# Kernel tuning notes

Measured on AMD Instinct MI355X. Metric: run time of the kernel, lower is better.

Reference implementation:

```python
"""Hybrid autoregressive decoder trunk: 4 layers with interleaved and parallel token mixers.

Inputs:
  x          (BATCH, SEQ, D_MODEL) float32   residual stream
  c          (BATCH, D_MODEL)      float32   per-sequence conditioning vector
  positions  (BATCH, SEQ)          int32     token positions (rotary angles)
  + stacked per-layer weights (see setup_inputs)
Output:
  (BATCH, SEQ, D_MODEL)

Even layers: stick-breaking attention heads || dilated sliding-window softmax heads,
  one combined input projection, outputs concatenated into one output projection.
Odd layers: multi-head latent attention (low-rank KV, decoupled rotary key).
Every branch also produces a SiLU gate path of its own width (Mamba-block style);
there is no separate channel mixer. Every sub-layer: pre-RMSNorm + adaLN shift/scale/gate from c.
"""
import math
import jax, jax.numpy as jnp
from jax import lax
import numpy as np

D_MODEL = 4096
BATCH = 2
SEQ = 4096
DEPTH = 4

HEAD_DIM = 128
N_HEADS_SB = D_MODEL // (2 * HEAD_DIM)
N_HEADS_DIL = D_MODEL // (2 * HEAD_DIM)
DIL_PATTERNS = ((128, 1), (512, 4), (2048, 16))
N_HEADS_MLA = D_MODEL // HEAD_DIM
Q_LORA = D_MODEL // 4
KV_LORA = 512
QK_NOPE = 128
QK_ROPE = 64
V_HEAD = 128
ROPE_THETA = 10000.0
EPS = 1e-6
Q_BLOCK = 128
ADA_SCALE = 0.5
N_EVEN = (DEPTH + 1) // 2
N_ODD = DEPTH // 2
W_SB = N_HEADS_SB * HEAD_DIM
W_DIL = N_HEADS_DIL * HEAD_DIM
EVEN_IN = 4 * W_SB + 4 * W_DIL
QK_HEAD = QK_NOPE + QK_ROPE
MLA_WIDTH = N_HEADS_MLA * V_HEAD
ODD_IN = Q_LORA + KV_LORA + QK_ROPE + MLA_WIDTH


def rms_norm(x, w):
    xf = x.astype(jnp.float32)
    y = xf * lax.rsqrt(jnp.mean(xf * xf, axis=-1, keepdims=True) + EPS)
    return (y * w.astype(jnp.float32)).astype(x.dtype)


def rope_tables(positions, dim):
    inv = ROPE_THETA ** (-jnp.arange(0, dim, 2, dtype=jnp.float32) / dim)
    ang = positions.astype(jnp.float32)[..., None] * inv
    return jnp.cos(ang)[:, :, None, :], jnp.sin(ang)[:, :, None, :]


def apply_rope(x, cos, sin):
    x1, x2 = jnp.split(x.astype(jnp.float32), 2, axis=-1)
    out = jnp.concatenate([x1 * cos - x2 * sin, x2 * cos + x1 * sin], axis=-1)
    return out.astype(x.dtype)


def modulation(c, w, b):
    mod = jax.nn.silu(c) @ w + b
    shift, scale, gate = jnp.split(mod, 3, axis=-1)
    return shift[:, None], scale[:, None], gate[:, None]


def _to_blocks(x):
    b, s, h, d = x.shape
    return x.reshape(b, s // Q_BLOCK, Q_BLOCK, h, d).transpose(1, 0, 2, 3, 4)


def _from_blocks(y):
    nb, b, q, h, d = y.shape
    return y.transpose(1, 0, 2, 3, 4).reshape(b, nb * q, h, d)


def stick_breaking_attention(q, k, v):
    """A[t,s] = sigmoid(z_ts) * prod_{s<j<t} (1 - sigmoid(z_tj)), s < t; z = q.k/sqrt(d)."""
    b, s, h, d = q.shape
    scale = 1.0 / math.sqrt(d)
    key_pos = jnp.arange(s)

    def one_block(args):
        qb, q0 = args
        z = jnp.einsum('bqhd,bkhd->bhqk', qb, k,
                       preferred_element_type=jnp.float32) * scale
        qpos = q0 + jnp.arange(Q_BLOCK)
        before = key_pos[None, :] < qpos[:, None]
        log_keep = jnp.where(before, jax.nn.log_sigmoid(-z), 0.0)
        excl = lax.cumsum(log_keep, axis=3, reverse=True) - log_keep
        w = jnp.where(before, jnp.exp(jax.nn.log_sigmoid(z) + excl), 0.0)
        return jnp.einsum('bhqk,bkhd->bqhd', w.astype(v.dtype), v)

    starts = jnp.arange(s // Q_BLOCK) * Q_BLOCK
    return _from_blocks(lax.map(one_block, (_to_blocks(q), starts)))


def _strided_band_attention(q, k, v, dil, span, scale):
    """Causal softmax over keys at distances 0, dil, 2*dil, ..., span*dil from each query.
    Keys are gathered by stride (residue classes mod dil), then a banded 128-block pass.
    Returns output (B,S,H,D) float32 and log-sum-exp (B,S,H)."""
    b, s, h, d = q.shape
    unit = dil * Q_BLOCK
    s_pad = -(-s // unit) * unit
    nb = s_pad // unit

    def to_res(x):
        x = jnp.pad(x, ((0, 0), (0, s_pad - s), (0, 0), (0, 0)))
        x = x.reshape(b, s_pad // dil, dil, h, d).transpose(0, 2, 1, 3, 4)
        return x.reshape(b * dil, nb, Q_BLOCK, h, d)

    def with_prev(x):
        prev = jnp.pad(x[:, :-1], ((0, 0), (1, 0), (0, 0), (0, 0), (0, 0)))
        return jnp.concatenate([prev, x], axis=2)

    def from_res(x):
        tail = x.shape[3:]
        x = x.reshape((b, dil, s_pad // dil) + tail)
        x = jnp.moveaxis(x, 1, 2)
        return x.reshape((b, s_pad) + tail)[:, :s]

    qr = to_res(q)
    kb = with_prev(to_res(k))
    vb = with_prev(to_res(v))
    scores = jnp.einsum('nbqhd,nbkhd->nbqhk', qr, kb,
                        preferred_element_type=jnp.float32) * scale
    qi = jnp.arange(Q_BLOCK)[:, None] + Q_BLOCK
    ki = jnp.arange(2 * Q_BLOCK)[None, :]
    dist = qi - ki
    band = (dist >= 0) & (dist <= span)
    has_prev = (jnp.arange(nb)[:, None, None] > 0) | (ki >= Q_BLOCK)[None]
    valid = band[None] & has_prev
    scores = jnp.where(valid[None, :, :, None, :], scores, -jnp.inf)
    lse = jax.nn.logsumexp(scores, axis=-1)
    p = jnp.exp(scores - lse[..., None])
    o = jnp.einsum('nbqhk,nbkhd->nbqhd', p, vb.astype(jnp.float32))
    return from_res(o), from_res(lse)


def dilated_window_attention(q, k, v):
    """LongNet mixture: per head, softmax attention under each (window, dilation) pattern,
    merged with weights proportional to each pattern's softmax denominator."""
    scale = 1.0 / math.sqrt(q.shape[-1])
    outs, lses = [], []
    for window, dil in DIL_PATTERNS:
        o, lse = _strided_band_attention(q, k, v, dil, window // dil, scale)
        outs.append(o)
        lses.append(lse)
    wts = jax.nn.softmax(jnp.stack(lses, axis=0), axis=0)
    out = jnp.einsum('pbsh,pbshd->bshd', wts, jnp.stack(outs, axis=0))
    return out.astype(q.dtype)


def causal_softmax_attention(q, k, v):
    s = q.shape[1]
    scale = 1.0 / math.sqrt(q.shape[-1])
    key_pos = jnp.arange(s)

    def one_block(args):
        qb, q0 = args
        z = jnp.einsum('bqhd,bkhd->bhqk', qb, k,
                       preferred_element_type=jnp.float32) * scale
        causal = key_pos[None, :] <= (q0 + jnp.arange(Q_BLOCK))[:, None]
        p = jax.nn.softmax(jnp.where(causal, z, -jnp.inf), axis=-1)
        return jnp.einsum('bhqk,bkhd->bqhd', p.astype(v.dtype), v)

    starts = jnp.arange(s // Q_BLOCK) * Q_BLOCK
    return _from_blocks(lax.map(one_block, (_to_blocks(q), starts)))


def even_mixer(h, w_in, q_norm, k_norm, w_out, cos, sin):
    b, s, _ = h.shape
    proj = h @ w_in
    cuts = np.cumsum([W_SB] * 4 + [W_DIL] * 3).tolist()
    q_sb, k_sb, v_sb, g_sb, q_dl, k_dl, v_dl, g_dl = jnp.split(proj, cuts, axis=-1)
    o_sb = stick_breaking_attention(q_sb.reshape(b, s, N_HEADS_SB, HEAD_DIM),
                                    k_sb.reshape(b, s, N_HEADS_SB, HEAD_DIM),
                                    v_sb.reshape(b, s, N_HEADS_SB, HEAD_DIM))
    q_dl = apply_rope(rms_norm(q_dl.reshape(b, s, N_HEADS_DIL, HEAD_DIM), q_norm), cos, sin)
    k_dl = apply_rope(rms_norm(k_dl.reshape(b, s, N_HEADS_DIL, HEAD_DIM), k_norm), cos, sin)
    o_dl = dilated_window_attention(q_dl, k_dl, v_dl.reshape(b, s, N_HEADS_DIL, HEAD_DIM))
    mixed = jnp.concatenate([o_sb.reshape(b, s, W_SB) * jax.nn.silu(g_sb),
                             o_dl.reshape(b, s, W_DIL) * jax.nn.silu(g_dl)], axis=-1)
    return mixed @ w_out


def odd_mixer(h, w_in, q_lat_norm, kv_lat_norm, w_uq, w_ukv, q_norm, k_norm, w_out, cos, sin):
    b, s, _ = h.shape
    proj = h @ w_in
    cuts = np.cumsum([Q_LORA, KV_LORA, QK_ROPE]).tolist()
    c_q, c_kv, k_pe, g = jnp.split(proj, cuts, axis=-1)
    q = (rms_norm(c_q, q_lat_norm) @ w_uq).reshape(b, s, N_HEADS_MLA, QK_HEAD)
    kv = (rms_norm(c_kv, kv_lat_norm) @ w_ukv).reshape(b, s, N_HEADS_MLA, QK_NOPE + V_HEAD)
    k_nope, v = jnp.split(kv, [QK_NOPE], axis=-1)
    k_pe = jnp.broadcast_to(k_pe[:, :, None, :], (b, s, N_HEADS_MLA, QK_ROPE))
    k = jnp.concatenate([k_nope, k_pe], axis=-1)
    q = rms_norm(q, q_norm)
    k = rms_norm(k, k_norm)
    q = jnp.concatenate([q[..., :QK_NOPE], apply_rope(q[..., QK_NOPE:], cos, sin)], axis=-1)
    k = jnp.concatenate([k[..., :QK_NOPE], apply_rope(k[..., QK_NOPE:], cos, sin)], axis=-1)
    o = causal_softmax_attention(q, k, v)
    return (o.reshape(b, s, MLA_WIDTH) * jax.nn.silu(g)) @ w_out


def setup_inputs(seed: int = 0) -> dict:
    key = jax.random.key(seed)
    ks = jax.random.split(key, 20)
    f32 = jnp.float32

    def nrm(k, shape, scale):
        return jax.random.normal(k, shape, f32) * scale

    def gain(k, shape):
        return 1.0 + 0.02 * jax.random.normal(k, shape, f32)

    x = nrm(ks[0], (BATCH, SEQ, D_MODEL), 1.0)
    c = nrm(ks[1], (BATCH, D_MODEL), 1.0)
    positions = (jnp.arange(SEQ, dtype=jnp.int32)[None, :]
                 + jax.random.randint(ks[2], (BATCH, 1), 0, 1024, dtype=jnp.int32))
    return {
        "x": x,
        "c": c,
        "positions": positions,
        "ada_w": nrm(ks[3], (DEPTH, D_MODEL, 3 * D_MODEL), ADA_SCALE * D_MODEL ** -0.5),
        "ada_b": nrm(ks[4], (DEPTH, 3 * D_MODEL), 0.01),
        "norm_w": gain(ks[5], (DEPTH, D_MODEL)),
        "ev_w_in": nrm(ks[6], (N_EVEN, D_MODEL, EVEN_IN), D_MODEL ** -0.5),
        "ev_q_norm": gain(ks[7], (N_EVEN, HEAD_DIM)),
        "ev_k_norm": gain(ks[8], (N_EVEN, HEAD_DIM)),
        "ev_w_out": nrm(ks[9], (N_EVEN, W_SB + W_DIL, D_MODEL), (W_SB + W_DIL) ** -0.5),
        "od_w_in": nrm(ks[10], (N_ODD, D_MODEL, ODD_IN), D_MODEL ** -0.5),
        "od_q_lat_norm": gain(ks[11], (N_ODD, Q_LORA)),
        "od_kv_lat_norm": gain(ks[12], (N_ODD, KV_LORA)),
        "od_w_uq": nrm(ks[13], (N_ODD, Q_LORA, N_HEADS_MLA * QK_HEAD), Q_LORA ** -0.5),
        "od_w_ukv": nrm(ks[14], (N_ODD, KV_LORA, N_HEADS_MLA * (QK_NOPE + V_HEAD)), KV_LORA ** -0.5),
        "od_q_norm": gain(ks[15], (N_ODD, QK_HEAD)),
        "od_k_norm": gain(ks[16], (N_ODD, QK_HEAD)),
        "od_w_out": nrm(ks[17], (N_ODD, MLA_WIDTH, D_MODEL), MLA_WIDTH ** -0.5),
    }


def reference(x, c, positions, ada_w, ada_b, norm_w, ev_w_in, ev_q_norm, ev_k_norm, ev_w_out,
              od_w_in, od_q_lat_norm, od_kv_lat_norm, od_w_uq, od_w_ukv, od_q_norm, od_k_norm,
              od_w_out):
    cos_full, sin_full = rope_tables(positions, HEAD_DIM)
    cos_mla, sin_mla = rope_tables(positions, QK_ROPE)
    for layer in range(DEPTH):
        shift, scale, gate = modulation(c, ada_w[layer], ada_b[layer])
        h = rms_norm(x, norm_w[layer]) * (1.0 + scale) + shift
        if layer % 2 == 0:
            i = layer // 2
            y = even_mixer(h, ev_w_in[i], ev_q_norm[i], ev_k_norm[i], ev_w_out[i],
                           cos_full, sin_full)
        else:
            i = layer // 2
            y = odd_mixer(h, od_w_in[i], od_q_lat_norm[i], od_kv_lat_norm[i], od_w_uq[i],
                          od_w_ukv[i], od_q_norm[i], od_k_norm[i], od_w_out[i],
                          cos_mla, sin_mla)
        x = x + gate * y
    return x
```

## Files before the change

kernel.hip:

```cpp
#include <hip/hip_runtime.h>
#include <cstdio>
#include <cstdint>

#ifndef MK_N_LAUNCHES
#define MK_N_LAUNCHES 1
#endif

#define LAS __attribute__((address_space(3)))
#define GAS __attribute__((address_space(1)))
typedef unsigned short bf16_t;
typedef short bf16x8 __attribute__((ext_vector_type(8)));
typedef short s16x4 __attribute__((ext_vector_type(4)));
typedef float f32x2 __attribute__((ext_vector_type(2)));
typedef float f32x4 __attribute__((ext_vector_type(4)));
typedef float f32x16 __attribute__((ext_vector_type(16)));
typedef unsigned u32x2 __attribute__((ext_vector_type(2)));
typedef unsigned u32x4 __attribute__((ext_vector_type(4)));
typedef __bf16 hbf16x2 __attribute__((ext_vector_type(2)));

constexpr int NB = 2, SEQ = 4096, DM = 4096, MTOK = NB * SEQ, DEPTH = 4;
constexpr int EVEN_IN = 16384, ODD_IN = 5696, ODD_INP = 5888;
constexpr int EVEN_LD = EVEN_IN + 2176;
constexpr int QLORA = 1024, KVLORA = 512, NH_MLA = 32, NH_SB = 16, NH_DL = 16;
constexpr int UQ_N = 6144, UKV_N = 8192;
// ... 170 lines not shown
                  *(u32x4*)(KF + trow * 192 + wc * 32 + fq * 8) = w; }
                { const f32x4 a0 = acc[ai][1][m][0] * rkv, a1 = acc[ai][1][m][1] * rkv; u32x4 w;
                  w.x = cvtpk(a0[0], a0[1]); w.y = cvtpk(a0[2], a0[3]); w.z = cvtpk(a1[0], a1[1]); w.w = cvtpk(a1[2], a1[3]);
                  *(u32x4*)(VF + trow * 128 + wc * 32 + fq * 8) = w; } }
        asm volatile("" ::: "memory");
        if (ropel) {
            u32x4 R8[8];
#pragma unroll
            for (int rr = 0; rr < 8; ++rr) { const size_t row = (size_t)u.pm * BM + rl0 + (rr >> 2) * HALF + (rr & 3) * 16; R8[rr] = *(const u32x4*)(P2 + row * ODD_INP + OC_KPE + wc * 32 + fq * 8); }
#pragma unroll
            for (int rr = 0; rr < 8; ++rr) { const size_t row = (size_t)u.pm * BM + rl0 + (rr >> 2) * HALF + (rr & 3) * 16; const int srow = (int)(row & (SEQ - 1));
                const float rk = rk8[rr]; const size_t trow = (size_t)bh * SEQ + srow;
                float x[8]; unpack8(R8[rr], x);
                u32x2 o1, o2;
                o1.x = cvtpk(x[0] * rk, x[1] * rk); o1.y = cvtpk(x[2] * rk, x[3] * rk); o2.x = cvtpk(x[4] * rk, x[5] * rk); o2.y = cvtpk(x[6] * rk, x[7] * rk);
                *(u32x2*)(KF + trow * 192 + 128 + q4) = o1; *(u32x2*)(KF + trow * 192 + 160 + q4) = o2; }
        }
    }
};
struct EpiEvenIn {
    static constexpr bool PERM = true;
    bf16_t* O;
    const float* qn; const float* kn;
    const unsigned short* cosF; const unsigned short* sinF;
    LAS unsigned char* xl;
    __device__ __forceinline__ void operator()(const f32x4 (&acc)[2][2][4][2], const Unit& u, int wr, int wc, int fr, int fq) const {
        asm volatile("" : "+v"(fr), "+v"(fq));
        const int row0 = u.pm * BM + wr * 64 + fr, col0 = u.pn * BM + wc * 32 + 8 * fq;
        const int seg = u.pn >> 3;
        if (seg == 4 || seg == 5) {
            const int rl0 = wr * 64 + fr, i4 = 4 * (4 * wc + fq);
            LAS float* X = (LAS float*)xl;
            u32x2 ct[8], st[8];
#pragma unroll
            for (int rr = 0; rr < 8; ++rr) { const size_t row = (size_t)u.pm * BM + rl0 + (rr >> 2) * HALF + (rr & 3) * 16;
                ct[rr] = *(const u32x2*)(cosF + row * 64 + i4); st[rr] = *(const u32x2*)(sinF + row * 64 + i4); }
#pragma unroll
            for (int ai = 0; ai < 2; ++ai)
#pragma unroll
                for (int m = 0; m < 4; ++m) { const int rloc = rl0 + ai * HALF + m * 16;
#pragma unroll
                    for (int bj = 0; bj < 2; ++bj) { const f32x4 x = acc[ai][bj][m][0], y = acc[ai][bj][m][1];
                        float s = ((x[0] * x[0] + x[1] * x[1]) + (x[2] * x[2] + x[3] * x[3])) + ((y[0] * y[0] + y[1] * y[1]) + (y[2] * y[2] + y[3] * y[3]));
                        s = sum16(s); s = sum32(s);
                        if (fq == 0) X[(rloc * 2 + bj) * 4 + wc] = s; } }
            asm volatile("s_waitcnt lgkmcnt(0)" ::: "memory"); __builtin_amdgcn_s_barrier(); asm volatile("" ::: "memory");
            const float* wv = (seg == 4) ? qn : kn; const float osc = (seg == 4) ? QS128 : 1.0f;
            const f32x4 w1 = *(const f32x4*)(wv + i4), w2 = *(const f32x4*)(wv + 64 + i4);
#pragma unroll
            for (int ai = 0; ai < 2; ++ai)
#pragma unroll
                for (int m = 0; m < 4; ++m) { const int rloc = rl0 + ai * HALF + m * 16; const size_t row = (size_t)u.pm * BM + rloc;
                    const u32x2 cq = ct[ai * 4 + m], sq_ = st[ai * 4 + m];
                    const f32x4 c = {h_lo(cq.x), h_hi(cq.x), h_lo(cq.y), h_hi(cq.y)}, sn = {h_lo(sq_.x), h_hi(sq_.x), h_lo(sq_.y), h_hi(sq_.y)};
                    const f32x4 xs0 = *(const LAS f32x4*)(X + (rloc * 2 + 0) * 4), xs1 = *(const LAS f32x4*)(X + (rloc * 2 + 1) * 4);
#pragma unroll
                    for (int bj = 0; bj < 2; ++bj) { const f32x4 xs = bj ? xs1 : xs0;
                        const float rinv = __builtin_amdgcn_rsqf(((xs[0] + xs[1]) + (xs[2] + xs[3])) * (1.0f / 128.0f) + EPS);
                        const f32x4 y1 = acc[ai][bj][m][0] * w1 * rinv, y2 = acc[ai][bj][m][1] * w2 * rinv;
                        const f32x4 o1 = (y1 * c - y2 * sn) * osc, o2 = (y2 * c + y1 * sn) * osc;
                        u32x4 w; w.x = cvtpk(o1[0], o1[1]); w.y = cvtpk(o1[2], o1[3]); w.z = cvtpk(o2[0], o2[1]); w.w = cvtpk(o2[2], o2[3]);
                        *(u32x4*)(O + row * EVEN_LD + col0 + bj * HALF) = w; } }
            return;
        }
        const float sc = (seg == 0) ? QS128 : 1.f; const bool act = (seg == 3) || (seg == 7);
#pragma unroll
        for (int ai = 0; ai < 2; ++ai)
#pragma unroll
            for (int m = 0; m < 4; ++m) { bf16_t* rowp = O + (size_t)(row0 + ai * HALF + m * 16) * EVEN_LD + col0;
#pragma unroll
                for (int bj = 0; bj < 2; ++bj) { f32x4 v0 = acc[ai][bj][m][0] * sc, v1 = acc[ai][bj][m][1] * sc;
                    if (act) {
#pragma unroll
                        for (int j = 0; j < 4; ++j) { v0[j] = silu_f(v0[j]); v1[j] = silu_f(v1[j]); } }
                    u32x4 w; w.x = cvtpk(v0[0], v0[1]); w.y = cvtpk(v0[2], v0[3]); w.z = cvtpk(v1[0], v1[1]); w.w = cvtpk(v1[2], v1[3]);
                    *(u32x4*)(rowp + bj * HALF) = w; } }
    }
// ... 241 lines not shown
#define KSWZ(row, colB) ((row) * 256 + ((colB) ^ ((((row) & 7) | ((((row) >> 4) & 1) << 3)) << 4)))
#define KRSWZ(row, colB) ((row) * 128 + ((colB) ^ ((((row) >> 1) & 7) << 4)))
__device__ __forceinline__ int v_st(int k, int c) { const int kk = (k & ~0xC) | ((k & 4) << 1) | ((k & 8) >> 1); return ((kk >> 3) * 4 + (c >> 5)) * 512 + ((kk & 7) * 32 + (c & 31)) * 2; }
__device__ __forceinline__ int v_rd_base(int lane) { return ((lane & 3) << 3) | (((lane >> 2) & 3) << 6) | (((lane >> 4) & 1) << 5) | (((lane >> 5) & 1) << 8); }
constexpr int v_rd_off(int d0, int ks, int half) { return d0 * 512 + ks * 4096 + half * 2048; }
__device__ __forceinline__ int crow(int r, int hi) { return (r & 3) + 8 * (r >> 2) + 4 * hi; }
__device__ __forceinline__ float xhalf(float v, int hi) {
    auto rr = __builtin_amdgcn_permlane32_swap(__float_as_uint(v), __float_as_uint(v), false, false);
    return __uint_as_float(hi ? rr[0] : rr[1]);
}
__device__ __forceinline__ void mask_tile(f32x16& p0, f32x16& p1, int dq, unsigned W) {
    const float NEG = -__builtin_inff();
#pragma unroll
    for (int r = 0; r < 16; ++r) {
        const int c = (r & 3) + 8 * (r >> 2);
        if ((unsigned)(dq - c) >= W) p0[r] = NEG;
        if ((unsigned)(dq - c - 32) >= W) p1[r] = NEG;
    }
}
#define PK4(P, B_, OUT) do { unsigned a0 = cvtpk(P[B_+0], P[B_+1]), a1 = cvtpk(P[B_+2], P[B_+3]);                          \
        unsigned b0 = cvtpk(P[B_+4], P[B_+5]), b1 = cvtpk(P[B_+6], P[B_+7]);                                             \
        auto r0 = __builtin_amdgcn_permlane32_swap(a0, b0, false, false); auto r1 = __builtin_amdgcn_permlane32_swap(a1, b1, false, false); \
        u32x4 w = {r0[0], r1[0], r0[1], r1[1]}; OUT = __builtin_bit_cast(bf16x8, w); } while (0)
__device__ __forceinline__ void softmax_tile(f32x16& p0, f32x16& p1, float& m_reg, float& l_reg, float& alpha) {
    float pmax = p0[0];
#pragma unroll
    for (int r = 1; r < 16; ++r) pmax = fmaxf(pmax, p0[r]);
#pragma unroll
    for (int r = 0; r < 16; ++r) pmax = fmaxf(pmax, p1[r]);
    { auto rr = __builtin_amdgcn_permlane32_swap(__float_as_uint(pmax), __float_as_uint(pmax), false, false);
      pmax = fmaxf(__uint_as_float(rr[0]), __uint_as_float(rr[1])); }
    float mn;
    if (__all((pmax - m_reg) <= THR2)) { mn = m_reg; alpha = 1.f; }
    else { mn = fmaxf(m_reg, pmax); alpha = __builtin_amdgcn_exp2f(m_reg - mn); m_reg = mn; }
#pragma unroll
    for (int r = 0; r < 16; ++r) p0[r] = __builtin_amdgcn_exp2f(p0[r] - mn);
#pragma unroll
    for (int r = 0; r < 16; ++r) p1[r] = __builtin_amdgcn_exp2f(p1[r] - mn);
    float ps = 0.f;
#pragma unroll
    for (int r = 0; r < 16; ++r) ps += p0[r];
#pragma unroll
    for (int r = 0; r < 16; ++r) ps += p1[r];
    { auto rr = __builtin_amdgcn_permlane32_swap(__float_as_uint(ps), __float_as_uint(ps), false, false);
      ps = __uint_as_float(rr[0]) + __uint_as_float(rr[1]); }
    l_reg = l_reg * alpha + ps;
}
__device__ __forceinline__ void sb_half(f32x16& p, float rin, float& rout, int hi) {
#pragma unroll
    for (int r = 0; r < 16; ++r) p[r] = __builtin_amdgcn_rcpf(1.f + __builtin_amdgcn_exp2f(p[r]));
    float s[4], q[4], R[4];
#pragma unroll
    for (int g = 0; g < 4; ++g) s[g] = (p[4 * g] * p[4 * g + 1]) * (p[4 * g + 2] * p[4 * g + 3]);
#pragma unroll
    for (int g = 0; g < 4; ++g) q[g] = xhalf(s[g], hi);
    R[3] = rin; R[2] = R[3] * (s[3] * q[3]); R[1] = R[2] * (s[2] * q[2]); R[0] = R[1] * (s[1] * q[1]);
    rout = R[0] * (s[0] * q[0]);
#pragma unroll
    for (int g = 0; g < 4; ++g) {
        float run = hi ? R[g] : R[g] * q[g];
#pragma unroll
        for (int i = 3; i >= 0; --i) { const float ui = p[4 * g + i]; p[4 * g + i] = (1.f - ui) * run; run *= ui; }
    }
}
__device__ __forceinline__ void sb_tile(f32x16& p0, f32x16& p1, float& carry, int hi) {
    float mid, nc;
    sb_half(p1, carry, mid, hi);
    sb_half(p0, mid, nc, hi);
    carry = nc;
}
template <bool MLA>
__device__ __forceinline__ void qkt(f32x16& p0, f32x16& p1, LAS unsigned char* lds, int KB, int r32, int hi, const bf16x8* qr, const bf16x8* qrr, bool a0, bool a1) {
    constexpr int NF = MLA ? 12 : 8, D = 8;
    const float NEG = -__builtin_inff();
    unsigned kb[4];
#pragma unroll
    for (int dd = 0; dd < 4; ++dd) kb[dd] = (unsigned)(K_OFF + KB * SHM_K + KSWZ(r32, (dd * 16 + hi * 8) * 2));
    const unsigned krb = (unsigned)(KR_OFF + KB * SHM_KR);
#define KADDR(i) ((i) < 8 ? (kb[(i) & 3] ^ ((unsigned)(((i) & 7) >> 2) << 7)) : krb + (unsigned)KRSWZ(r32, ((((i) < 8 ? 8 : (i)) - 8) * 16 + hi * 8) * 2))
#define KHOFF(i) ((i) < 8 ? 32u * 256u : 32u * 128u)
#define QFRAG(i) ((i) < 8 ? qr[(i) < 8 ? (i) : 0] : qrr[(i) < 8 ? 0 : (i) - 8])
    bf16x8 F[D];
    if (a0 && a1) {
#pragma unroll
        for (int s_ = 0; s_ < D; ++s_) F[s_] = *(const LAS bf16x8*)(lds + KADDR(s_ % NF) + (s_ / NF) * KHOFF(s_ % NF));
        SBAR();
#pragma unroll
        for (int r = 0; r < 16; ++r) { p0[r] = 0.f; p1[r] = 0.f; }
        __builtin_amdgcn_s_setprio(1);
#pragma unroll
        for (int s_ = 0; s_ < 2 * NF; ++s_) { const int i = s_ % NF;
            if (s_ < NF) p0 = __builtin_amdgcn_mfma_f32_32x32x16_bf16(F[s_ % D], QFRAG(i), p0, 0, 0, 0);
            else p1 = __builtin_amdgcn_mfma_f32_32x32x16_bf16(F[s_ % D], QFRAG(i), p1, 0, 0, 0);
            if (s_ + D < 2 * NF) F[s_ % D] = *(const LAS bf16x8*)(lds + KADDR((s_ + D) % NF) + ((s_ + D) / NF) * KHOFF((s_ + D) % NF));
            SBAR(); }
    } else if (a0) {
#pragma unroll
        for (int s_ = 0; s_ < D; ++s_) F[s_] = *(const LAS bf16x8*)(lds + KADDR(s_));
        SBAR();
#pragma unroll
        for (int r = 0; r < 16; ++r) { p0[r] = 0.f; p1[r] = NEG; }
        __builtin_amdgcn_s_setprio(1);
#pragma unroll
        for (int s_ = 0; s_ < NF; ++s_) { p0 = __builtin_amdgcn_mfma_f32_32x32x16_bf16(F[s_ % D], QFRAG(s_), p0, 0, 0, 0);
            if (s_ + D < NF) F[s_ % D] = *(const LAS bf16x8*)(lds + KADDR(s_ + D));
            SBAR(); }
    } else {
#pragma unroll
        for (int s_ = 0; s_ < D; ++s_) F[s_] = *(const LAS bf16x8*)(lds + KADDR(s_) + KHOFF(s_));
        SBAR();
#pragma unroll
        for (int r = 0; r < 16; ++r) { p1[r] = 0.f; p0[r] = NEG; }
        __builtin_amdgcn_s_setprio(1);
#pragma unroll
        for (int s_ = 0; s_ < NF; ++s_) { p1 = __builtin_amdgcn_mfma_f32_32x32x16_bf16(F[s_ % D], QFRAG(s_), p1, 0, 0, 0);
            if (s_ + D < NF) F[s_ % D] = *(const LAS bf16x8*)(lds + KADDR(s_ + D) + KHOFF(s_ + D));
            SBAR(); }
    }
    __builtin_amdgcn_s_setprio(0);
#undef KADDR
#undef KHOFF
#undef QFRAG
}
__device__ __forceinline__ void pv_tile(f32x16* o, unsigned vb0, const f32x16& p0, const f32x16& p1, bool a0, bool a1) {
#define TRRD(dst, off) asm volatile("ds_read_b64_tr_b16 %0, %1 offset:%2" : "=&v"(dst) : "v"(vb0), "i"(off) : "memory")
#define PV_RD(ks, S) do { constexpr int b_ = V_OFF + v_rd_off(0, ks, 0); \
        TRRD(S##l0, b_); TRRD(S##h0, b_ + 2048); TRRD(S##l1, b_ + 512); TRRD(S##h1, b_ + 512 + 2048); TRRD(S##l2, b_ + 1024); TRRD(S##h2, b_ + 1024 + 2048); TRRD(S##l3, b_ + 1536); TRRD(S##h3, b_ + 1536 + 2048); } while (0)
#define PV_MM(S, P, B_) do { bf16x8 pa; PK4(P, B_, pa); __builtin_amdgcn_s_setprio(1); \
        o[0] = __builtin_amdgcn_mfma_f32_32x32x16_bf16(pa, (bf16x8){S##l0[0], S##l0[1], S##l0[2], S##l0[3], S##h0[0], S##h0[1], S##h0[2], S##h0[3]}, o[0], 0, 0, 0);   \
        o[1] = __builtin_amdgcn_mfma_f32_32x32x16_bf16(pa, (bf16x8){S##l1[0], S##l1[1], S##l1[2], S##l1[3], S##h1[0], S##h1[1], S##h1[2], S##h1[3]}, o[1], 0, 0, 0);   \
        o[2] = __builtin_amdgcn_mfma_f32_32x32x16_bf16(pa, (bf16x8){S##l2[0], S##l2[1], S##l2[2], S##l2[3], S##h2[0], S##h2[1], S##h2[2], S##h2[3]}, o[2], 0, 0, 0);   \
        o[3] = __builtin_amdgcn_mfma_f32_32x32x16_bf16(pa, (bf16x8){S##l3[0], S##l3[1], S##l3[2], S##l3[3], S##h3[0], S##h3[1], S##h3[2], S##h3[3]}, o[3], 0, 0, 0); __builtin_amdgcn_s_setprio(0); } while (0)
    s16x4 Al0, Al1, Al2, Al3, Ah0, Ah1, Ah2, Ah3, Bl0, Bl1, Bl2, Bl3, Bh0, Bh1, Bh2, Bh3;
    if (a0) {
        PV_RD(0, A); PV_RD(1, B);
// ... 85 lines not shown
    for (int d = 0; d < 4; ++d)
#pragma unroll
        for (int r = 0; r < 16; ++r) o[d][r] = 0.f;
    float m_reg = -1e30f, l_reg = 0.f, carry = SB ? 1.f : 0.f;
#define TILE_FLAGS(t, act_, needm_, kb_) const int kb_ = TILE_J(t) * KVBLK; bool act_, needm_, a0_, a1_; \
        if (MLA) { a0_ = kb_ <= qlo + QBLK - 1; a1_ = kb_ + 32 <= qlo + QBLK - 1; needm_ = kb_ + KVBLK - 1 > qlo; } \
        else if (DIL) { a0_ = (kb_ <= qlo + QBLK - 1) && (kb_ + 31 >= qlo - 128); a1_ = (kb_ + 32 <= qlo + QBLK - 1) && (kb_ + KVBLK - 1 >= qlo - 128); \
                        needm_ = (kb_ + KVBLK - 1 > qlo) || (kb_ <= qlo + QBLK - 1 - 129); } \
        else { a0_ = kb_ <= qlo + QBLK - 2; a1_ = kb_ + 32 <= qlo + QBLK - 2; needm_ = kb_ + KVBLK - 1 > qlo - 1; } \
        act_ = a0_ || a1_;
    LAS unsigned* flg = (LAS unsigned*)(lds + FLG_OFF);
    constexpr bool NOPP = true;
    const bool h0 = NOPP ? true : (wid < 4);
#define SBDONE(td) ({ bool r_ = false; if constexpr (SB) { const u32x4 f0_ = *(const LAS u32x4*)(flg + ((td) & 1) * 8), f1_ = *(const LAS u32x4*)(flg + ((td) & 1) * 8 + 4); \
            r_ = (f0_.x & f0_.y & f0_.z & f0_.w & f1_.x & f1_.y & f1_.z & f1_.w) != 0u; } r_; })
    VM_WAIT();
    __syncthreads();
    bool stopped = false;
    for (int t = 0; t < NT; ++t) {
        if (SB && (NOPP || !h0) && t >= 1) { if (SBDONE(t - 1)) break; }
        if (t + 1 < NT) TDMA(TILE_J(t + 1), (t + 1) & 1);
        TILE_FLAGS(t, act_, needm_, kb_)
        f32x16 p0, p1;
        if (act_) qkt<MLA>(p0, p1, lds, t & 1, r32, hi, qr, qrr, a0_, a1_);
        if constexpr (!NOPP) __syncthreads();
        if (SB && !NOPP && h0 && t >= 1) { if (SBDONE(t - 1)) { stopped = true; break; } }
        if (act_) {
            if (needm_) { if (SB) mask_tile(p0, p1, qm - kb_ - 1, 0x7fffffffu); else mask_tile(p0, p1, qm - kb_, DIL ? 129u : 0x7fffffffu); }
            if constexpr (SB) { sb_tile(p0, p1, carry, hi); }
            else { float alpha_; softmax_tile(p0, p1, m_reg, l_reg, alpha_);
                if (__any(alpha_ < 1.f)) { if (hi == 0) al_l[r32] = alpha_; LDS_WAIT();
#pragma unroll
                    for (int d_ = 0; d_ < 4; ++d_)
#pragma unroll
                        for (int r = 0; r < 16; ++r) o[d_][r] *= al_l[crow(r, hi)]; } }
            pv_tile(o, vb0 + (unsigned)((t & 1) * SHM_V), p0, p1, a0_, a1_); }
        if constexpr (SB) { const bool dn_ = __all(carry <= SB_DONE); if (lane == 0) flg[(t & 1) * 8 + wid] = dn_ ? 1u : 0u; }
        VM_WAIT();
        __syncthreads();
    }
    if (!NOPP && h0 && !stopped) __syncthreads();
#undef SBDONE
#undef TILE_FLAGS
#undef TDMA
#undef TILE_J
    u32x4 gpre[8];
    if (b.G) {
#pragma unroll
        for (int i = 0; i < 8; ++i) { const int id = lane + 64 * i, row = id >> 4, c = id & 15; gpre[i] = *(const u32x4*)(b.G + (size_t)(wid * QBLK + row) * gs + c * 8); } }
    if constexpr (!SB) {
        if (hi == 0) li_l[r32] = l_reg;
        LDS_WAIT();
        if constexpr (DIL) { if (hi == 0) b.LSE[(size_t)(wid * QBLK + r32) * ls] = m_reg + __builtin_amdgcn_logf(l_reg); }
// ... 34 lines not shown
#pragma unroll
      for (int d0 = 0; d0 < 8; ++d0) qr[d0] = *(const bf16x8*)(qp + d0 * 16); }
    const unsigned rs2 = (unsigned)qs * 2u;
    const unsigned kl = (unsigned)(lane >> 4) * rs2 + ((((unsigned)lane & 15u) ^ ((unsigned)lane >> 4)) << 4);
    const unsigned vl = (unsigned)(((lane >> 2) & 3) | (((lane >> 4) & 1) << 3)) * rs2 + (unsigned)(((lane >> 5) * 32 + (lane & 3) * 8) * 2);
#define KDMA(hh) do { const char* kb_ = (const char*)b.K + (size_t)(hh) * 32 * rs2; _Pragma("unroll") for (int c_ = 0; c_ < 8; ++c_) \
        __builtin_amdgcn_global_load_lds((const unsigned*)(kb_ + (size_t)(4 * c_) * rs2 + (kl ^ (unsigned)(((c_ & 1) << 6) | ((c_ >> 2) << 7)))), (LAS unsigned*)(kbuf + c_ * 1024), 16, 0, 0); } while (0)
#define VDMA(hh) do { const char* vb_ = (const char*)b.V + (size_t)(hh) * 32 * rs2; _Pragma("unroll") for (int c_ = 0; c_ < 8; ++c_) \
        __builtin_amdgcn_global_load_lds((const unsigned*)(vb_ + (size_t)((((c_ >> 1) & 1) << 2) | ((c_ >> 2) << 4)) * rs2 + (c_ & 1) * 128 + vl), (LAS unsigned*)(vbuf + c_ * 1024), 16, 0, 0); } while (0)
    KDMA(hfirst); VDMA(hfirst);
    f32x16 o[4];
#pragma unroll
    for (int d = 0; d < 4; ++d)
#pragma unroll
        for (int r = 0; r < 16; ++r) o[d][r] = 0.f;
    float m_reg = -1e30f, l_reg = 0.f;
    const unsigned vb0 = (unsigned)(size_t)vbuf + (unsigned)v_rd_base(lane);
    unsigned kb[4];
#pragma unroll
    for (int dd = 0; dd < 4; ++dd) kb[dd] = (unsigned)(wid * 16384 + KSWZ(r32, (dd * 16 + hi * 8) * 2));
    const float NEG = -__builtin_inff();
    for (int i = 0; i < n; ++i) { const int hh = hfirst + i; const bool more = i + 1 < n;
        asm volatile("s_waitcnt vmcnt(8)" ::: "memory");
        f32x16 p;
#pragma unroll
        for (int r = 0; r < 16; ++r) p[r] = 0.f;
        { bf16x8 F[8];
#pragma unroll
          for (int d0 = 0; d0 < 8; ++d0) F[d0] = *(const LAS bf16x8*)(lds + (kb[d0 & 3] ^ ((unsigned)(d0 >> 2) << 7)));
          SBAR();
          __builtin_amdgcn_s_setprio(1);
#pragma unroll
          for (int d0 = 0; d0 < 8; ++d0) p = __builtin_amdgcn_mfma_f32_32x32x16_bf16(F[d0], qr[d0], p, 0, 0, 0);
          __builtin_amdgcn_s_setprio(0); }
        LDS_WAIT(); asm volatile("" ::: "memory");
        if (more) KDMA(hh + 1);
        if (hh == hlast || hh * 32 < qlo + 31 - 128) { const int dq = qm - hh * 32;
#pragma unroll
            for (int r = 0; r < 16; ++r) { const int c = (r & 3) + 8 * (r >> 2); if ((unsigned)(dq - c) >= 129u) p[r] = NEG; } }
        { float pmax = p[0];
#pragma unroll
          for (int r = 1; r < 16; ++r) pmax = fmaxf(pmax, p[r]);
          { auto rr = __builtin_amdgcn_permlane32_swap(__float_as_uint(pmax), __float_as_uint(pmax), false, false); pmax = fmaxf(__uint_as_float(rr[0]), __uint_as_float(rr[1])); }
          float mn, alpha;
          if (__all((pmax - m_reg) <= THR2)) { mn = m_reg; alpha = 1.f; }
          else { mn = fmaxf(m_reg, pmax); alpha = __builtin_amdgcn_exp2f(m_reg - mn); m_reg = mn; }
#pragma unroll
          for (int r = 0; r < 16; ++r) p[r] = __builtin_amdgcn_exp2f(p[r] - mn);
          float ps = 0.f;
#pragma unroll
          for (int r = 0; r < 16; ++r) ps += p[r];
          { auto rr = __builtin_amdgcn_permlane32_swap(__float_as_uint(ps), __float_as_uint(ps), false, false); ps = __uint_as_float(rr[0]) + __uint_as_float(rr[1]); }
          l_reg = l_reg * alpha + ps;
          if (__any(alpha < 1.f)) { if (hi == 0) al_l[r32] = alpha; LDS_WAIT();
#pragma unroll
              for (int d_ = 0; d_ < 4; ++d_)
#pragma unroll
                  for (int r = 0; r < 16; ++r) o[d_][r] *= al_l[crow(r, hi)];
              LDS_WAIT(); } }
        if (more) asm volatile("s_waitcnt vmcnt(8)" ::: "memory"); else asm volatile("s_waitcnt vmcnt(0)" ::: "memory");
        pv_tile(o, vb0, p, p, true, false);
        LDS_WAIT(); asm volatile("" ::: "memory");
        if (more) VDMA(hh + 1);
    }
#undef KDMA
#undef VDMA
    if (hi == 0) li_l[r32] = l_reg;
    LDS_WAIT();
    if (hi == 0) b.LSE[(size_t)r32 * ls] = m_reg + __builtin_amdgcn_logf(l_reg);
#pragma unroll
    for (int r = 0; r < 16; ++r) { const float rl = __builtin_amdgcn_rcpf(li_l[crow(r, hi)]);
// ... 80 lines not shown
        const int i = it / I_PER; int r = it % I_PER;
        if (r < I_EVIN) { const int nb = EVEN_IN / 64, kb = r / nb, nn = r % nb;
            const int n0 = nn * 64; const bool dl = n0 >= EC_QDL && n0 < EC_VDL;
            transpose_item((const float*)a.in[IN_EVWIN] + (size_t)i * DM * EVEN_IN, EVEN_IN, nullptr, (bf16_t*)(F.ws + WS_WEVIN) + (size_t)i * EVEN_IN * DM, DM, kb * 64, n0, dl ? (n0 & ~127) : n0, scr, F.lane, dl ? ((n0 >> 6) & 1) : -1); continue; } r -= I_EVIN;
        if (r < I_EVOUT) { const int nb = DM / 64, kb = r / nb, nn = r % nb;
            transpose_item((const float*)a.in[IN_EVWOUT] + (size_t)i * DM * DM, DM, nullptr, (bf16_t*)(F.ws + WS_WEVOUT) + (size_t)i * DM * DM, DM, kb * 64, nn * 64, nn * 64, scr, F.lane); continue; } r -= I_EVOUT;
        if (r < I_ODIN) { const int nb = ODD_IN / 64, kb = r / nb, nn = r % nb; const int n0 = nn * 64;
            const int brow = n0 < 1536 ? n0 : (n0 < 1600 ? OC_KPE + (n0 - 1536) : n0 - 64);
            transpose_item((const float*)a.in[IN_ODWIN] + (size_t)i * DM * ODD_IN, ODD_IN, nullptr, (bf16_t*)(F.ws + WS_WODIN) + (size_t)i * ODD_INP * DM, DM, kb * 64, n0, brow, scr, F.lane, n0 == 1536 ? 2 : -1); continue; } r -= I_ODIN;
        if (r < I_UQ) { const int nb = UQ_N / 64, kb = r / nb, nn = r % nb;
            transpose_item((const float*)a.in[IN_ODWUQ] + (size_t)i * QLORA * UQ_N, UQ_N, (const float*)a.in[IN_ODQLN] + i * QLORA, (bf16_t*)(F.ws + WS_WUQ) + (size_t)i * UQ_N * QLORA, QLORA, kb * 64, nn * 64, nn * 64, scr, F.lane); continue; } r -= I_UQ;
        if (r < I_UKV) { const int nb = UKV_N / 64, kb = r / nb, nn = r % nb;
            transpose_item((const float*)a.in[IN_ODWUKV] + (size_t)i * KVLORA * UKV_N, UKV_N, (const float*)a.in[IN_ODKVLN] + i * KVLORA, (bf16_t*)(F.ws + WS_WUKV) + (size_t)i * UKV_N * KVLORA, KVLORA, kb * 64, nn * 64, nn * 64, scr, F.lane); continue; } r -= I_UKV;
        { const int nb = DM / 64, kb = r / nb, nn = r % nb;
            transpose_item((const float*)a.in[IN_ODWOUT] + (size_t)i * DM * DM, DM, nullptr, (bf16_t*)(F.ws + WS_WODOUT) + (size_t)i * DM * DM, DM, kb * 64, nn * 64, nn * 64, scr, F.lane); }
    }
    const size_t gt = (size_t)F.vcu * NTHR + F.tid, NGT = (size_t)F.G * NTHR;
    for (size_t i = gt; i < (size_t)2 * 192 * DM / 8; i += NGT) { const size_t li = i / (192 * DM / 8), rem = i % (192 * DM / 8);
        *(u32x4*)((bf16_t*)(F.ws + WS_WODIN) + li * (size_t)ODD_INP * DM + (size_t)ODD_IN * DM + rem * 8) = (u32x4){0u, 0u, 0u, 0u}; }
    const int* pos = (const int*)a.in[IN_POS];
    for (size_t i = gt; i < (size_t)MTOK * 96; i += NGT) { const int tok = (int)(i / 96), j = (int)(i % 96);
        const float p = (float)pos[tok];
        if (j < 64) { const float inv = (float)pow(10000.0, -(double)j / 64.0); const float ang = p * inv;
            ((_Float16*)(F.ws + WS_COSF))[tok * 64 + j] = (_Float16)(float)cos((double)ang); ((_Float16*)(F.ws + WS_SINF))[tok * 64 + j] = (_Float16)(float)sin((double)ang); }
        else { const int jj = j - 64; const float inv = (float)pow(10000.0, -(double)jj / 32.0); const float ang = p * inv;
            ((float*)(F.ws + WS_COSM))[tok * 32 + jj] = (float)cos((double)ang); ((float*)(F.ws + WS_SINM))[tok * 32 + jj] = (float)sin((double)ang); } }
}

__device__ __forceinline__ void phase_h(Frame& F, CArgs& a, int layer, const float* xsrc) {
    F.refresh();
    const float* MOD = (const float*)(F.ws + WS_MOD); const float* nw = (const float*)a.in[IN_NORMW] + layer * DM;
    bf16_t* H = (bf16_t*)(F.ws + WS_H);
    LAS float* Acol = (LAS float*)F.lds; LAS float* Scol = Acol + DM;
    int cur_b = -1;
    for (int rb = F.vcu; rb < MTOK / 32; rb += F.G) {
        const int bb = rb / (SEQ / 32);
        if (bb != cur_b) { __syncthreads();
            const float* mp = MOD + (size_t)(layer * 2 + bb) * 12288;
            for (int i = F.tid; i < DM; i += NTHR) { Acol[i] = nw[i] * (1.0f + mp[DM + i]); Scol[i] = mp[i]; }
            __syncthreads(); cur_b = bb; }
#pragma unroll 1
        for (int rr = 0; rr < 4; ++rr) { const int row = rb * 32 + F.wave * 4 + rr;
            if (xsrc) {
            const f32x4* xr = (const f32x4*)(xsrc + (size_t)row * DM) + F.lane;
            f32x4 v[16]; float s = 0.f;
#pragma unroll
            for (int j = 0; j < 16; ++j) { v[j] = __builtin_nontemporal_load(xr + 64 * j); s += (v[j][0] * v[j][0] + v[j][1] * v[j][1]) + (v[j][2] * v[j][2] + v[j][3] * v[j][3]); }
// ... 81 lines not shown
}
__device__ __forceinline__ void phase_attn_mla(Frame& F, CArgs& a, int lp) {
    asm volatile("" : "+s"(F.ws), "+s"(F.vcu));
    const bf16_t* QR = (const bf16_t*)(F.ws + WS_QRAW); const bf16_t* KF = (const bf16_t*)(F.ws + WS_KF); const bf16_t* VF = (const bf16_t*)(F.ws + WS_VF);
    const bf16_t* P2 = (const bf16_t*)(F.ws + WS_PROJ); bf16_t* MX = (bf16_t*)(F.ws + WS_MIXED);
    const float* ssq = (const float*)(F.ws + WS_CTL + CTL_SSQCQ) + (size_t)lp * MTOK;
    for (int it = F.vcu; it < 512; it += F.G) { const int bh = it >> 3, x = it & 7, bb = bh >> 5, h = bh & 31;
        for (int pass = 0; pass < 2; ++pass) { const int qb = pass ? x : 15 - x;
            att::Blk k; const size_t t0 = (size_t)bb * SEQ + (size_t)qb * 256;
            k.Q = QR + t0 * UQ_N + h * 192;
            k.K = KF + (size_t)bh * SEQ * 192;
            k.V = VF + (size_t)bh * SEQ * 128;
            k.O = MX + t0 * DM + h * 128;
            k.G = P2 + t0 * ODD_INP + OC_G + h * 128;
            k.LSE = nullptr; k.P0 = qb * 256; k.dil = 1;
            k.ssq = ssq + t0; k.qw = (const float*)a.in[IN_ODQN] + lp * 192; k.cs = (const float*)(F.ws + WS_COSM) + t0 * 32; k.sn = (const float*)(F.ws + WS_SINM) + t0 * 32;
            att::attn_block<0>(k, F.lds, F.wv); } }
}

__device__ __forceinline__ void gemm_even_in(Frame& F, CArgs& a, int lp) {
    pg8::Gemm g{(const bf16_t*)(F.ws + WS_H), (const bf16_t*)(F.ws + WS_WEVIN) + (size_t)lp * EVEN_IN * DM, MTOK, EVEN_IN, DM, DM, DM};
    pg8::StaticOrder S; S.init(MTOK, EVEN_IN, F.G, (int)blockIdx.x);
    pg8::EpiEvenIn E{(bf16_t*)(F.ws + WS_PROJ), (const float*)a.in[IN_EVQN] + lp * 128, (const float*)a.in[IN_EVKN] + lp * 128,
                     (const unsigned short*)(F.ws + WS_COSF), (const unsigned short*)(F.ws + WS_SINF), F.lds + XCH_OFF};
    pg8::gemm_phase<pg8::EpiEvenIn, pg8::StaticOrder>(F.lds, g, S, E, F.wv);
}
__device__ __forceinline__ void gemm_odd_in(Frame& F, CArgs& a, int lp) {
    pg8::Gemm g{(const bf16_t*)(F.ws + WS_H), (const bf16_t*)(F.ws + WS_WODIN) + (size_t)lp * ODD_INP * DM, MTOK, ODD_INP, DM, DM, DM};
    pg8::StaticOrder S; S.init(MTOK, ODD_INP, F.G, (int)blockIdx.x);
    pg8::EpiBf16Op E{(bf16_t*)(F.ws + WS_PROJ), ODD_INP, 2, (const float*)a.in[IN_ODKN] + lp * 192, (const float*)(F.ws + WS_COSM), (const float*)(F.ws + WS_SINM), (float*)(F.ws + WS_CTL + CTL_SSQCQ) + (size_t)lp * MTOK, (float*)(F.ws + WS_CTL + CTL_SSQKV) + (size_t)lp * 2 * MTOK, (float*)(F.ws + WS_CTL + CTL_SSQKV) + (size_t)lp * 2 * MTOK + 1};
    pg8::gemm_phase<pg8::EpiBf16Op, pg8::StaticOrder>(F.lds, g, S, E, F.wv);
}
__device__ __forceinline__ void gemm_odd_up(Frame& F, CArgs& a, int lp) {
    { pg8::Gemm g{(const bf16_t*)(F.ws + WS_PROJ) + OC_CQ, (const bf16_t*)(F.ws + WS_WUQ) + (size_t)lp * UQ_N * QLORA, MTOK, UQ_N, QLORA, ODD_INP, QLORA};
      pg8::StaticOrder S; S.init(MTOK, UQ_N, F.G, (int)blockIdx.x);
      pg8::EpiBf16Op E{(bf16_t*)(F.ws + WS_QRAW), UQ_N, 0, nullptr, nullptr, nullptr, nullptr, nullptr, nullptr};
      pg8::gemm_phase<pg8::EpiBf16Op, pg8::StaticOrder>(F.lds, g, S, E, F.wv); }
    { pg8::Gemm g{(const bf16_t*)(F.ws + WS_PROJ) + OC_CKV, (const bf16_t*)(F.ws + WS_WUKV) + (size_t)lp * UKV_N * KVLORA, MTOK, UKV_N, KVLORA, ODD_INP, KVLORA};
      pg8::StaticOrder S; S.init(MTOK, UKV_N, F.G, (int)blockIdx.x);
      pg8::EpiKV E{(bf16_t*)(F.ws + WS_KF), (bf16_t*)(F.ws + WS_VF), (const bf16_t*)(F.ws + WS_PROJ), (const float*)(F.ws + WS_CTL + CTL_SSQKV) + (size_t)lp * 2 * MTOK, nullptr,
                   (const float*)a.in[IN_ODKN] + lp * 192, (const float*)(F.ws + WS_COSM), (const float*)(F.ws + WS_SINM), F.lds + XCH_OFF};
      pg8::gemm_phase<pg8::EpiKV, pg8::StaticOrder>(F.lds, g, S, E, F.wv); }
}
__device__ __forceinline__ void gemm_out(Frame& F, const bf16_t* Wt, const float* xs32, float* xo32, const float* gate) {
    unsigned short* XH = (unsigned short*)(F.ws + WS_XH);
    pg8::Gemm g{(const bf16_t*)(F.ws + WS_MIXED), Wt, MTOK, DM, DM, DM, DM};
    pg8::StaticOrder S; S.init(MTOK, DM, F.G, (int)blockIdx.x);
// ... 78 lines not shown
```

Before: 5.496 ms.

## Fold running-max subtraction into QK accumulator init; store rope tables as fp32

The softmax attention paths now seed the QK^T MFMA accumulator with -m_ref (the current running max), so the common no-rescale case can call exp2 directly without a per-element subtraction. The full rope cos/sin tables switch from fp16 to fp32, and the even-layer epilogue loads them in the inner loop instead of prefetching packed halves and unpacking. This trims VALU work in the softmax hot loop and restores precision in the rope tables. In exchange, the rope tables take twice the memory and bandwidth, and the load moves after the barrier, so its latency is no longer hidden.

```diff
diff --git a/kernel.hip b/kernel.hip
--- a/kernel.hip
+++ b/kernel.hip
@@ -216,7 +216,7 @@
     static constexpr bool PERM = true;
     bf16_t* O;
     const float* qn; const float* kn;
-    const unsigned short* cosF; const unsigned short* sinF;
+    const float* cosF; const float* sinF;
     LAS unsigned char* xl;
     __device__ __forceinline__ void operator()(const f32x4 (&acc)[2][2][4][2], const Unit& u, int wr, int wc, int fr, int fq) const {
         asm volatile("" : "+v"(fr), "+v"(fq));
@@ -225,10 +225,6 @@
         if (seg == 4 || seg == 5) {
             const int rl0 = wr * 64 + fr, i4 = 4 * (4 * wc + fq);
             LAS float* X = (LAS float*)xl;
-            u32x2 ct[8], st[8];
-#pragma unroll
-            for (int rr = 0; rr < 8; ++rr) { const size_t row = (size_t)u.pm * BM + rl0 + (rr >> 2) * HALF + (rr & 3) * 16;
-                ct[rr] = *(const u32x2*)(cosF + row * 64 + i4); st[rr] = *(const u32x2*)(sinF + row * 64 + i4); }
 #pragma unroll
             for (int ai = 0; ai < 2; ++ai)
 #pragma unroll
@@ -245,8 +241,7 @@
             for (int ai = 0; ai < 2; ++ai)
 #pragma unroll
                 for (int m = 0; m < 4; ++m) { const int rloc = rl0 + ai * HALF + m * 16; const size_t row = (size_t)u.pm * BM + rloc;
-                    const u32x2 cq = ct[ai * 4 + m], sq_ = st[ai * 4 + m];
-                    const f32x4 c = {h_lo(cq.x), h_hi(cq.x), h_lo(cq.y), h_hi(cq.y)}, sn = {h_lo(sq_.x), h_hi(sq_.x), h_lo(sq_.y), h_hi(sq_.y)};
+                    const f32x4 c = *(const f32x4*)(cosF + row * 64 + i4), sn = *(const f32x4*)(sinF + row * 64 + i4);
                     const f32x4 xs0 = *(const LAS f32x4*)(X + (rloc * 2 + 0) * 4), xs1 = *(const LAS f32x4*)(X + (rloc * 2 + 1) * 4);
 #pragma unroll
                     for (int bj = 0; bj < 2; ++bj) { const f32x4 xs = bj ? xs1 : xs0;
@@ -534,7 +529,7 @@
         unsigned b0 = cvtpk(P[B_+4], P[B_+5]), b1 = cvtpk(P[B_+6], P[B_+7]);                                             \
         auto r0 = __builtin_amdgcn_permlane32_swap(a0, b0, false, false); auto r1 = __builtin_amdgcn_permlane32_swap(a1, b1, false, false); \
         u32x4 w = {r0[0], r1[0], r0[1], r1[1]}; OUT = __builtin_bit_cast(bf16x8, w); } while (0)
-__device__ __forceinline__ void softmax_tile(f32x16& p0, f32x16& p1, float& m_reg, float& l_reg, float& alpha) {
+__device__ __forceinline__ void softmax_tile(f32x16& p0, f32x16& p1, float m_ref, float& m_reg, float& l_reg, float& alpha) {
     float pmax = p0[0];
 #pragma unroll
     for (int r = 1; r < 16; ++r) pmax = fmaxf(pmax, p0[r]);
@@ -542,13 +537,17 @@
     for (int r = 0; r < 16; ++r) pmax = fmaxf(pmax, p1[r]);
     { auto rr = __builtin_amdgcn_permlane32_swap(__float_as_uint(pmax), __float_as_uint(pmax), false, false);
       pmax = fmaxf(__uint_as_float(rr[0]), __uint_as_float(rr[1])); }
-    float mn;
-    if (__all((pmax - m_reg) <= THR2)) { mn = m_reg; alpha = 1.f; }
-    else { mn = fmaxf(m_reg, pmax); alpha = __builtin_amdgcn_exp2f(m_reg - mn); m_reg = mn; }
-#pragma unroll
-    for (int r = 0; r < 16; ++r) p0[r] = __builtin_amdgcn_exp2f(p0[r] - mn);
-#pragma unroll
-    for (int r = 0; r < 16; ++r) p1[r] = __builtin_amdgcn_exp2f(p1[r] - mn);
+    if (__all((pmax + (m_ref - m_reg)) <= THR2)) { alpha = 1.f;
+#pragma unroll
+        for (int r = 0; r < 16; ++r) p0[r] = __builtin_amdgcn_exp2f(p0[r]);
+#pragma unroll
+        for (int r = 0; r < 16; ++r) p1[r] = __builtin_amdgcn_exp2f(p1[r]);
+    } else { const float mn = fmaxf(m_reg, pmax + m_ref), dl = mn - m_ref; alpha = __builtin_amdgcn_exp2f(m_reg - mn); m_reg = mn;
+#pragma unroll
+        for (int r = 0; r < 16; ++r) p0[r] = __builtin_amdgcn_exp2f(p0[r] - dl);
+#pragma unroll
+        for (int r = 0; r < 16; ++r) p1[r] = __builtin_amdgcn_exp2f(p1[r] - dl);
+    }
     float ps = 0.f;
 #pragma unroll
     for (int r = 0; r < 16; ++r) ps += p0[r];
@@ -582,7 +581,7 @@
     carry = nc;
 }
 template <bool MLA>
-__device__ __forceinline__ void qkt(f32x16& p0, f32x16& p1, LAS unsigned char* lds, int KB, int r32, int hi, const bf16x8* qr, const bf16x8* qrr, bool a0, bool a1) {
+__device__ __forceinline__ void qkt(f32x16& p0, f32x16& p1, LAS unsigned char* lds, int KB, int r32, int hi, const bf16x8* qr, const bf16x8* qrr, bool a0, bool a1, float pinit) {
     constexpr int NF = MLA ? 12 : 8, D = 8;
     const float NEG = -__builtin_inff();
     unsigned kb[4];
@@ -598,7 +597,7 @@
         for (int s_ = 0; s_ < D; ++s_) F[s_] = *(const LAS bf16x8*)(lds + KADDR(s_ % NF) + (s_ / NF) * KHOFF(s_ % NF));
         SBAR();
 #pragma unroll
-        for (int r = 0; r < 16; ++r) { p0[r] = 0.f; p1[r] = 0.f; }
+        for (int r = 0; r < 16; ++r) { p0[r] = pinit; p1[r] = pinit; }
         __builtin_amdgcn_s_setprio(1);
 #pragma unroll
         for (int s_ = 0; s_ < 2 * NF; ++s_) { const int i = s_ % NF;
@@ -611,7 +610,7 @@
         for (int s_ = 0; s_ < D; ++s_) F[s_] = *(const LAS bf16x8*)(lds + KADDR(s_));
         SBAR();
 #pragma unroll
-        for (int r = 0; r < 16; ++r) { p0[r] = 0.f; p1[r] = NEG; }
+        for (int r = 0; r < 16; ++r) { p0[r] = pinit; p1[r] = NEG; }
         __builtin_amdgcn_s_setprio(1);
 #pragma unroll
         for (int s_ = 0; s_ < NF; ++s_) { p0 = __builtin_amdgcn_mfma_f32_32x32x16_bf16(F[s_ % D], QFRAG(s_), p0, 0, 0, 0);
@@ -622,7 +621,7 @@
         for (int s_ = 0; s_ < D; ++s_) F[s_] = *(const LAS bf16x8*)(lds + KADDR(s_) + KHOFF(s_));
         SBAR();
 #pragma unroll
-        for (int r = 0; r < 16; ++r) { p1[r] = 0.f; p0[r] = NEG; }
+        for (int r = 0; r < 16; ++r) { p1[r] = pinit; p0[r] = NEG; }
         __builtin_amdgcn_s_setprio(1);
 #pragma unroll
         for (int s_ = 0; s_ < NF; ++s_) { p1 = __builtin_amdgcn_mfma_f32_32x32x16_bf16(F[s_ % D], QFRAG(s_), p1, 0, 0, 0);
@@ -754,13 +753,14 @@
         if (t + 1 < NT) TDMA(TILE_J(t + 1), (t + 1) & 1);
         TILE_FLAGS(t, act_, needm_, kb_)
         f32x16 p0, p1;
-        if (act_) qkt<MLA>(p0, p1, lds, t & 1, r32, hi, qr, qrr, a0_, a1_);
+        const float m_ref_ = SB ? 0.f : (m_reg < -1e29f ? 0.f : m_reg);
+        if (act_) qkt<MLA>(p0, p1, lds, t & 1, r32, hi, qr, qrr, a0_, a1_, -m_ref_);
         if constexpr (!NOPP) __syncthreads();
         if (SB && !NOPP && h0 && t >= 1) { if (SBDONE(t - 1)) { stopped = true; break; } }
         if (act_) {
             if (needm_) { if (SB) mask_tile(p0, p1, qm - kb_ - 1, 0x7fffffffu); else mask_tile(p0, p1, qm - kb_, DIL ? 129u : 0x7fffffffu); }
             if constexpr (SB) { sb_tile(p0, p1, carry, hi); }
-            else { float alpha_; softmax_tile(p0, p1, m_reg, l_reg, alpha_);
+            else { float alpha_; softmax_tile(p0, p1, m_ref_, m_reg, l_reg, alpha_);
                 if (__any(alpha_ < 1.f)) { if (hi == 0) al_l[r32] = alpha_; LDS_WAIT();
 #pragma unroll
                     for (int d_ = 0; d_ < 4; ++d_)
@@ -841,9 +841,10 @@
     const float NEG = -__builtin_inff();
     for (int i = 0; i < n; ++i) { const int hh = hfirst + i; const bool more = i + 1 < n;
         asm volatile("s_waitcnt vmcnt(8)" ::: "memory");
+        const float m_ref = m_reg < -1e29f ? 0.f : m_reg;
         f32x16 p;
 #pragma unroll
-        for (int r = 0; r < 16; ++r) p[r] = 0.f;
+        for (int r = 0; r < 16; ++r) p[r] = -m_ref;
         { bf16x8 F[8];
 #pragma unroll
           for (int d0 = 0; d0 < 8; ++d0) F[d0] = *(const LAS bf16x8*)(lds + (kb[d0 & 3] ^ ((unsigned)(d0 >> 2) << 7)));
@@ -861,11 +862,13 @@
 #pragma unroll
           for (int r = 1; r < 16; ++r) pmax = fmaxf(pmax, p[r]);
           { auto rr = __builtin_amdgcn_permlane32_swap(__float_as_uint(pmax), __float_as_uint(pmax), false, false); pmax = fmaxf(__uint_as_float(rr[0]), __uint_as_float(rr[1])); }
-          float mn, alpha;
-          if (__all((pmax - m_reg) <= THR2)) { mn = m_reg; alpha = 1.f; }
-          else { mn = fmaxf(m_reg, pmax); alpha = __builtin_amdgcn_exp2f(m_reg - mn); m_reg = mn; }
-#pragma unroll
-          for (int r = 0; r < 16; ++r) p[r] = __builtin_amdgcn_exp2f(p[r] - mn);
+          float alpha;
+          if (__all((pmax + (m_ref - m_reg)) <= THR2)) { alpha = 1.f;
+#pragma unroll
+              for (int r = 0; r < 16; ++r) p[r] = __builtin_amdgcn_exp2f(p[r]); }
+          else { const float mn = fmaxf(m_reg, pmax + m_ref), dl = mn - m_ref; alpha = __builtin_amdgcn_exp2f(m_reg - mn); m_reg = mn;
+#pragma unroll
+              for (int r = 0; r < 16; ++r) p[r] = __builtin_amdgcn_exp2f(p[r] - dl); }
           float ps = 0.f;
 #pragma unroll
           for (int r = 0; r < 16; ++r) ps += p[r];
@@ -992,7 +995,7 @@
     for (size_t i = gt; i < (size_t)MTOK * 96; i += NGT) { const int tok = (int)(i / 96), j = (int)(i % 96);
         const float p = (float)pos[tok];
         if (j < 64) { const float inv = (float)pow(10000.0, -(double)j / 64.0); const float ang = p * inv;
-            ((_Float16*)(F.ws + WS_COSF))[tok * 64 + j] = (_Float16)(float)cos((double)ang); ((_Float16*)(F.ws + WS_SINF))[tok * 64 + j] = (_Float16)(float)sin((double)ang); }
+            ((float*)(F.ws + WS_COSF))[tok * 64 + j] = (float)cos((double)ang); ((float*)(F.ws + WS_SINF))[tok * 64 + j] = (float)sin((double)ang); }
         else { const int jj = j - 64; const float inv = (float)pow(10000.0, -(double)jj / 32.0); const float ang = p * inv;
             ((float*)(F.ws + WS_COSM))[tok * 32 + jj] = (float)cos((double)ang); ((float*)(F.ws + WS_SINM))[tok * 32 + jj] = (float)sin((double)ang); } }
 }
@@ -1120,7 +1123,7 @@
     pg8::Gemm g{(const bf16_t*)(F.ws + WS_H), (const bf16_t*)(F.ws + WS_WEVIN) + (size_t)lp * EVEN_IN * DM, MTOK, EVEN_IN, DM, DM, DM};
     pg8::StaticOrder S; S.init(MTOK, EVEN_IN, F.G, (int)blockIdx.x);
     pg8::EpiEvenIn E{(bf16_t*)(F.ws + WS_PROJ), (const float*)a.in[IN_EVQN] + lp * 128, (const float*)a.in[IN_EVKN] + lp * 128,
-                     (const unsigned short*)(F.ws + WS_COSF), (const unsigned short*)(F.ws + WS_SINF), F.lds + XCH_OFF};
+                     (const float*)(F.ws + WS_COSF), (const float*)(F.ws + WS_SINF), F.lds + XCH_OFF};
     pg8::gemm_phase<pg8::EpiEvenIn, pg8::StaticOrder>(F.lds, g, S, E, F.wv);
 }
 __device__ __forceinline__ void gemm_odd_in(Frame& F, CArgs& a, int lp) {
```

New measurement: 5.485 ms. About the same (-0.2%).
